# Optimization experiments

Hardware: AMD Instinct MI355X
Metric: run time of the kernel (lower is better)

The kernel has to match this reference:

```python
"""Hybrid backbone block for a diffusion / flow-matching generator over latent tokens.

Two trunk layers. Each layer: half-step SwiGLU FFN -> parallel token mixers (multi-scale pooling,
GQA with qk-RMSNorm and 2-D axial rotary, chunked spatial-gating MLP) merged by per-branch sigmoid
gates -> half-step SwiGLU FFN. Every sub-layer is pre-RMSNorm + adaLN (shift, scale, gate) from SiLU(c)
for latent tokens and from SiLU(c_ctx) for context tokens. Context tokens share the trunk weights and
form an un-noised prefix: they read only context tokens; latent tokens read all context keys in attention.

Inputs:  x (BATCH, SEQ, D_MODEL), c (BATCH, D_MODEL), ctx (BATCH, CTX_LEN, D_MODEL), c_ctx (D_MODEL,)
         plus per-layer weights stacked on a leading DEPTH axis.
Output:  (BATCH, SEQ, D_MODEL) latent stream after the final RMSNorm.
"""
import jax, jax.numpy as jnp
from jax import lax

D_MODEL = 1024
BATCH = 16
SEQ = 2048
DEPTH = 2

GRID_W = 64
CTX_LEN = 256
N_HEADS = 8
N_KV_HEADS = 2
HEAD_DIM = 64
ATTN_WIDTH = N_HEADS * HEAD_DIM
KV_WIDTH = N_KV_HEADS * HEAD_DIM
Q_BLOCK = 128
ROPE_THETA = 10000.0
POOL_WINDOWS = (2, 4, 8, 16)
POOL_GROUPS = 4
POOL_GROUP_DIM = 64
POOL_WIDTH = POOL_GROUPS * POOL_GROUP_DIM
SGU_GROUPS = 4
SGU_GROUP_DIM = 64
SGU_WIDTH = SGU_GROUPS * SGU_GROUP_DIM
CHUNK = 128
N_BRANCHES = 3
D_FF = 2816
EPS = 1e-6
N_MOD = 9
OFF_Q = 0
OFF_K = OFF_Q + ATTN_WIDTH
OFF_V = OFF_K + KV_WIDTH
OFF_POOL = OFF_V + KV_WIDTH
OFF_SGU = OFF_POOL + POOL_WIDTH
OFF_GATE = OFF_SGU + 2 * SGU_WIDTH
IN_COLS = OFF_GATE + N_BRANCHES * D_MODEL


def rms_norm(x, g):
    xf = x.astype(jnp.float32)
    y = xf * lax.rsqrt(jnp.mean(xf * xf, axis=-1, keepdims=True) + EPS)
    return (y * g.astype(jnp.float32)).astype(x.dtype)


def modulate(x, g, shift, scale):
    return rms_norm(x, g) * (1 + scale) + shift


def adaln(cond, w, b):
    mod = jax.nn.silu(cond) @ w + b
    return jnp.split(mod[..., None, :], N_MOD, axis=-1)


def swiglu(x, w13, w2):
    a, b = jnp.split(x @ w13, 2, axis=-1)
    return (jax.nn.silu(a) * b) @ w2


def split_cols(p):
    return (p[..., OFF_Q:OFF_K], p[..., OFF_K:OFF_V], p[..., OFF_V:OFF_POOL],
            p[..., OFF_POOL:OFF_SGU], p[..., OFF_SGU:OFF_GATE], p[..., OFF_GATE:IN_COLS])


def axial_rope_tables(L):
    rows = L // GRID_W
    row = jnp.broadcast_to(jnp.arange(rows, dtype=jnp.int32)[:, None], (rows, GRID_W)).reshape(-1)
    col = jnp.broadcast_to(jnp.arange(GRID_W, dtype=jnp.int32)[None, :], (rows, GRID_W)).reshape(-1)
    half = HEAD_DIM // 2
    inv_freq = ROPE_THETA ** (-jnp.arange(0, half, 2, dtype=jnp.float32) / half)
    ang = jnp.stack([row.astype(jnp.float32)[:, None] * inv_freq[None, :],
                     col.astype(jnp.float32)[:, None] * inv_freq[None, :]])
    return jnp.cos(ang), jnp.sin(ang)


def rope_1d(x, cos, sin):
    cos = cos.astype(x.dtype)[None, :, None, :]
    sin = sin.astype(x.dtype)[None, :, None, :]
    x1, x2 = jnp.split(x, 2, axis=-1)
    return jnp.concatenate([x1 * cos - x2 * sin, x2 * cos + x1 * sin], axis=-1)


def apply_axial_rope(x, cos, sin):
    xr, xc = jnp.split(x, 2, axis=-1)
    return jnp.concatenate([rope_1d(xr, cos[0], sin[0]), rope_1d(xc, cos[1], sin[1])], axis=-1)


def gqa_softmax(q, k, v):
    s = jnp.einsum('bqkgd,bskd->bkgqs', q, k).astype(jnp.float32) * (HEAD_DIM ** -0.5)
    p = jax.nn.softmax(s, axis=-1).astype(v.dtype)
    return jnp.einsum('bkgqs,bskd->bqkgd', p, v)


def latent_attention(q, k_lat, v_lat, k_ctx, v_ctx):
    B, L = q.shape[0], q.shape[1]
    G = N_HEADS // N_KV_HEADS
    k_all = jnp.concatenate([k_lat, k_ctx], axis=1)
    v_all = jnp.concatenate([v_lat, v_ctx], axis=1)
    nblk = L // Q_BLOCK
    qb = q.reshape(B, nblk, Q_BLOCK, N_KV_HEADS, G, HEAD_DIM).transpose(1, 0, 2, 3, 4, 5)
    out = lax.map(lambda qblk: gqa_softmax(qblk, k_all, v_all), qb)
    return out.transpose(1, 0, 2, 3, 4, 5).reshape(B, L, ATTN_WIDTH)


def context_attention(q, k, v):
    B, C = q.shape[0], q.shape[1]
    G = N_HEADS // N_KV_HEADS
    out = gqa_softmax(q.reshape(B, C, N_KV_HEADS, G, HEAD_DIM), k, v)
    return out.reshape(B, C, ATTN_WIDTH)


def pool_mix(x, w, scale):
    B, L = x.shape[0], x.shape[1]
    xg = x.reshape(B, L, POOL_GROUPS, POOL_GROUP_DIM)
    xf = xg.astype(jnp.float32)
    cs = jnp.concatenate([jnp.zeros((B, 1, POOL_GROUPS, POOL_GROUP_DIM), jnp.float32),
                          jnp.cumsum(xf, axis=1)], axis=1)
    t = jnp.arange(L, dtype=jnp.int32)
    means = []
    for gi, win in enumerate(POOL_WINDOWS):
        lo = jnp.clip(t - win // 2, 0, L)
        hi = jnp.clip(t + win // 2, 0, L)
        cnt = (hi - lo).astype(jnp.float32)[None, :, None]
        means.append((cs[:, hi, gi] - cs[:, lo, gi]) / cnt)
    pooled = (jnp.stack(means, axis=2) - xf).astype(x.dtype)
    y = jnp.einsum('blgc,gcd->blgd', pooled, w).reshape(B, L, POOL_WIDTH)
    return y * scale


def sgu_mix(uv, norm_g, w_s, b_s):
    B, L = uv.shape[0], uv.shape[1]
    u, v = jnp.split(jax.nn.gelu(uv), 2, axis=-1)
    v = rms_norm(v, norm_g)
    vc = v.reshape(B, L // CHUNK, CHUNK, SGU_GROUPS, SGU_GROUP_DIM)
    s = jnp.einsum('gts,bnsgc->bntgc', w_s, vc) + b_s.T[None, None, :, :, None]
    return u * s.reshape(B, L, SGU_WIDTH)


def merge_branches(pool_out, attn_out, sgu_out, gate_logits, w_br_pool, w_br_attn, w_br_sgu, w_out):
    g = jax.nn.sigmoid(gate_logits)
    merged = (g[..., :D_MODEL] * (pool_out @ w_br_pool)
              + g[..., D_MODEL:2 * D_MODEL] * (attn_out @ w_br_attn)
              + g[..., 2 * D_MODEL:] * (sgu_out @ w_br_sgu))
    return merged @ w_out


def setup_inputs(seed: int = 0) -> dict:
    key = jax.random.key(seed)
    ks = jax.random.split(key, 26)
    f32 = jnp.float32

    def nrm(k, shape, scale):
        return jax.random.normal(k, shape, f32) * scale

    def gain(k, shape):
        return 1.0 + 0.05 * jax.random.normal(k, shape, f32)

    D = D_MODEL
    return {
        'x': nrm(ks[0], (BATCH, SEQ, D), 1.0),
        'c': nrm(ks[1], (BATCH, D), 1.0),
        'ctx': nrm(ks[2], (BATCH, CTX_LEN, D), 1.0),
        'c_ctx': nrm(ks[3], (D,), 1.0),
        'w_ada': nrm(ks[4], (DEPTH, D, N_MOD * D), 0.5 * D ** -0.5),
        'b_ada': nrm(ks[5], (DEPTH, N_MOD * D), 0.02),
        'norm_ffn1': gain(ks[6], (DEPTH, D)),
        'ffn1_w13': nrm(ks[7], (DEPTH, D, 2 * D_FF), D ** -0.5),
        'ffn1_w2': nrm(ks[8], (DEPTH, D_FF, D), D_FF ** -0.5),
        'norm_mix': gain(ks[9], (DEPTH, D)),
        'w_in': nrm(ks[10], (DEPTH, D, IN_COLS), D ** -0.5),
        'q_norm': gain(ks[11], (DEPTH, HEAD_DIM)),
        'k_norm': gain(ks[12], (DEPTH, HEAD_DIM)),
        'pool_w': nrm(ks[13], (DEPTH, POOL_GROUPS, POOL_GROUP_DIM, POOL_GROUP_DIM), POOL_GROUP_DIM ** -0.5),
        'pool_scale': gain(ks[14], (DEPTH, POOL_WIDTH)),
        'sgu_norm': gain(ks[15], (DEPTH, SGU_WIDTH)),
        'sgu_w': nrm(ks[16], (DEPTH, SGU_GROUPS, CHUNK, CHUNK), CHUNK ** -0.5),
        'sgu_b': 1.0 + nrm(ks[17], (DEPTH, SGU_GROUPS, CHUNK), 0.02),
        'w_br_pool': nrm(ks[18], (DEPTH, POOL_WIDTH, D), POOL_WIDTH ** -0.5),
        'w_br_attn': nrm(ks[19], (DEPTH, ATTN_WIDTH, D), ATTN_WIDTH ** -0.5),
        'w_br_sgu': nrm(ks[20], (DEPTH, SGU_WIDTH, D), SGU_WIDTH ** -0.5),
        'w_out': nrm(ks[21], (DEPTH, D, D), D ** -0.5),
        'norm_ffn2': gain(ks[22], (DEPTH, D)),
        'ffn2_w13': nrm(ks[23], (DEPTH, D, 2 * D_FF), D ** -0.5),
        'ffn2_w2': nrm(ks[24], (DEPTH, D_FF, D), D_FF ** -0.5),
        'final_norm': gain(ks[25], (D,)),
    }


def reference(x, c, ctx, c_ctx, w_ada, b_ada, norm_ffn1, ffn1_w13, ffn1_w2, norm_mix, w_in,
              q_norm, k_norm, pool_w, pool_scale, sgu_norm, sgu_w, sgu_b, w_br_pool, w_br_attn,
              w_br_sgu, w_out, norm_ffn2, ffn2_w13, ffn2_w2, final_norm):
    B, L = x.shape[0], x.shape[1]
    C = ctx.shape[1]
    cos, sin = axial_rope_tables(L)
    h, hc = x, ctx
    for l in range(DEPTH):
        last = l == DEPTH - 1
        m = adaln(c, w_ada[l], b_ada[l])
        mc = adaln(c_ctx, w_ada[l], b_ada[l])

        h = h + 0.5 * m[2] * swiglu(modulate(h, norm_ffn1[l], m[0], m[1]), ffn1_w13[l], ffn1_w2[l])
        hc = hc + 0.5 * mc[2] * swiglu(modulate(hc, norm_ffn1[l], mc[0], mc[1]), ffn1_w13[l], ffn1_w2[l])

        hn = modulate(h, norm_mix[l], m[3], m[4])
        hnc = modulate(hc, norm_mix[l], mc[3], mc[4])
        q, k, v, pool_in, sgu_in, gate_logits = split_cols(hn @ w_in[l])
        q = apply_axial_rope(rms_norm(q.reshape(B, L, N_HEADS, HEAD_DIM), q_norm[l]), cos, sin)
        k = apply_axial_rope(rms_norm(k.reshape(B, L, N_KV_HEADS, HEAD_DIM), k_norm[l]), cos, sin)
        v = v.reshape(B, L, N_KV_HEADS, HEAD_DIM)
        if last:
            kv_c = hnc @ w_in[l][:, OFF_K:OFF_POOL]
            k_c, v_c = kv_c[..., :KV_WIDTH], kv_c[..., KV_WIDTH:]
        else:
            q_c, k_c, v_c, pool_c, sgu_c, gate_c = split_cols(hnc @ w_in[l])
        k_c = rms_norm(k_c.reshape(B, C, N_KV_HEADS, HEAD_DIM), k_norm[l])
        v_c = v_c.reshape(B, C, N_KV_HEADS, HEAD_DIM)

        attn = latent_attention(q, k, v, k_c, v_c)
        out = merge_branches(pool_mix(pool_in, pool_w[l], pool_scale[l]), attn,
                             sgu_mix(sgu_in, sgu_norm[l], sgu_w[l], sgu_b[l]), gate_logits,
                             w_br_pool[l], w_br_attn[l], w_br_sgu[l], w_out[l])
        h = h + m[5] * out

        if not last:
            q_c = rms_norm(q_c.reshape(B, C, N_HEADS, HEAD_DIM), q_norm[l])
            attn_c = context_attention(q_c, k_c, v_c)
            out_c = merge_branches(pool_mix(pool_c, pool_w[l], pool_scale[l]), attn_c,
                                   sgu_mix(sgu_c, sgu_norm[l], sgu_w[l], sgu_b[l]), gate_c,
                                   w_br_pool[l], w_br_attn[l], w_br_sgu[l], w_out[l])
            hc = hc + mc[5] * out_c
            hc = hc + 0.5 * mc[8] * swiglu(modulate(hc, norm_ffn2[l], mc[6], mc[7]), ffn2_w13[l], ffn2_w2[l])

        h = h + 0.5 * m[8] * swiglu(modulate(h, norm_ffn2[l], m[6], m[7]), ffn2_w13[l], ffn2_w2[l])
    return rms_norm(h, final_norm)
```

## Files before the change

kernel.hip:

```cpp
#include <hip/hip_runtime.h>
#include <hip/hip_cooperative_groups.h>
#include <cstdio>
#include <cstdint>
namespace cg = cooperative_groups;

#ifndef REPEAT_MASK
#define REPEAT_MASK 0
#endif
#ifndef EXTRA_BAR
#define EXTRA_BAR 0
#endif
#ifndef MK_ONE_LAUNCH
#define MK_ONE_LAUNCH 1
#endif

#define LAS __attribute__((address_space(3)))
typedef unsigned short bf16_t;
typedef short bf16x8 __attribute__((ext_vector_type(8)));
typedef float f32x4 __attribute__((ext_vector_type(4)));
typedef float f32x16 __attribute__((ext_vector_type(16)));
typedef unsigned u32x4 __attribute__((ext_vector_type(4)));
typedef unsigned u32x2 __attribute__((ext_vector_type(2)));
typedef float f32x2_t __attribute__((ext_vector_type(2)));
typedef __bf16 bf16x2_t __attribute__((ext_vector_type(2)));

constexpr int DM = 1024, NBATCH = 16, SEQ = 2048, CTXL = 256;
constexpr int TL = NBATCH * SEQ;
constexpr int TC = NBATCH * CTXL;
constexpr int TT = TL + TC;
constexpr int DFF = 2816, NIN = 4608, NPC = 1536, NGC = 3072, NMOD = 9 * DM;
constexpr int KVPOS = SEQ + CTXL;
constexpr float EPS = 1e-6f;
constexpr float QSCALE = 0.125f * 1.4426950408889634f;

constexpr size_t MiB = 1u << 20;
constexpr size_t al256(size_t x) { return (x + 255) & ~(size_t)255; }
constexpr size_t SZ_W13 = (size_t)2 * DFF * DM * 2, SZ_W2 = (size_t)DM * DFF * 2, SZ_WIN = (size_t)NIN * DM * 2, SZ_WSQ = (size_t)DM * DM * 2;
constexpr size_t WS_W13A = 0;
constexpr size_t WS_W2A = WS_W13A + SZ_W13;
constexpr size_t WS_WIN = WS_W2A + SZ_W2;
constexpr size_t WS_WCAT = WS_WIN + SZ_WIN;
constexpr size_t WS_WOUT = WS_WCAT + SZ_WSQ;
constexpr size_t WS_W13B = WS_WOUT + SZ_WSQ;
constexpr size_t WS_W2B = WS_W13B + SZ_W13;
constexpr size_t WS_SGUW = WS_W2B + SZ_W2;
constexpr size_t WS_MOD = al256(WS_SGUW + 4 * 128 * 128 * 2);
constexpr size_t WS_B13A = al256(WS_MOD + (size_t)2 * 17 * NMOD * 4);
constexpr size_t WS_BIN = al256(WS_B13A + (size_t)17 * 2 * DFF * 4);
constexpr size_t WS_B13B = al256(WS_BIN + (size_t)17 * NIN * 4);
// ... 53 lines not shown
        if (L < n1) {
            map_tile(L, u);
        } else if (L - n1 < n2) { u.pm = pm0_2 + (L - n1); u.pn = pn0_2; }
        else return false;
        if (nb == 3) { u.k0 = br * 256 + (br >> 1) * 256; u.nt = 4 + 4 * (br & 1); }
        else { u.k0 = 0; u.nt = ntk; }
        u.tag = (nb == 3) ? br : 0; u.te = 0;
        return true;
    }
};
__device__ __forceinline__ TileSched make_sched(int nM1, int nN1, int K) {
    TileSched s; s.c = blockIdx.x; s.G = gridDim.x; s.nM1 = nM1; s.nN1 = nN1; s.n1 = nM1 * nN1; s.pn0_1 = 0; s.n2 = 0; s.pm0_2 = 0; s.pn0_2 = 0; s.nb = 1;
    s.ntk = K / BK; s.sk = 0; s.P = 1; s.R = 0; s.s = 0; s.e = 0; s.ttot = 0; s.slots = nullptr; s.flags = nullptr; s.epoch = 0; return s;
}
__device__ __forceinline__ TileSched make_streamk(int nM1, int nN1, int K, float* slots, unsigned* flags, unsigned epoch) {
    TileSched s = make_sched(nM1, nN1, K);
    s.sk = 1; s.P = K / (2 * BK); s.R = s.n1 / s.G; s.ttot = (s.n1 - s.R * s.G) * s.P;
    s.s = (int)((long long)s.c * s.ttot / s.G); s.e = (int)((long long)(s.c + 1) * s.ttot / s.G);
    s.slots = slots; s.flags = flags; s.epoch = epoch;
    return s;
}

__device__ __forceinline__ int unit_mb(const Unit& u) { return u.pm < 128 ? (u.pm >> 3) : 16; }

struct EpiSwiGLU {
    bf16_t* act; const float* bias; const float* ssq;
    __device__ __forceinline__ void operator()(f32x4 (&acc)[2][2][4][2], const Unit& u, int wr, int wc, int fr, int fq) const {
        const int mb = unit_mb(u);
        const float* bp = bias + (size_t)mb * (2 * DFF) + u.pn * 256 + wc * 32 + 8 * fq;
        f32x4 ba[2], bb[2];
#pragma unroll
        for (int n = 0; n < 2; ++n) { ba[n] = *(const f32x4*)(bp + 4 * n); bb[n] = *(const f32x4*)(bp + 128 + 4 * n); }
        const int row0 = u.pm * 256 + wr * 64 + fr;
        bf16_t* op = act + (size_t)row0 * DFF + u.pn * 128 + wc * 32 + 8 * fq;
#pragma unroll
        for (int ai = 0; ai < 2; ++ai)
#pragma unroll
            for (int m = 0; m < 4; ++m) {
                const int ro = ai * 128 + m * 16;
                const float r = __builtin_amdgcn_rsqf(ssq[row0 + ro] * (1.f / DM) + EPS);
                f32x4 a0 = acc[ai][0][m][0] * r + ba[0], a1 = acc[ai][0][m][1] * r + ba[1], b0 = acc[ai][1][m][0] * r + bb[0], b1 = acc[ai][1][m][1] * r + bb[1];
                f32x4 o0, o1;
#pragma unroll
                for (int i = 0; i < 4; ++i) { o0[i] = a0[i] * b0[i] * sigm(a0[i]); o1[i] = a1[i] * b1[i] * sigm(a1[i]); }
                u32x4 w; w.x = cvtpk(o0[0], o0[1]); w.y = cvtpk(o0[2], o0[3]); w.z = cvtpk(o1[0], o1[1]); w.w = cvtpk(o1[2], o1[3]);
                *(u32x4*)(op + (size_t)ro * DFF) = w;
            }
    }
};
struct EpiIn {
    bf16_t* P; bf16_t* G; const float* bias; const float* ssq;
    __device__ __forceinline__ void operator()(f32x4 (&acc)[2][2][4][2], const Unit& u, int wr, int wc, int fr, int fq) const {
        const int mb = unit_mb(u);
        const int colt = u.pn * 256, cw = wc * 32 + 8 * fq;
        const float* bp = bias + (size_t)mb * NIN + colt + cw;
        f32x4 bv[2][2];
#pragma unroll
        for (int bj = 0; bj < 2; ++bj)
#pragma unroll
            for (int n = 0; n < 2; ++n) bv[bj][n] = *(const f32x4*)(bp + bj * 128 + 4 * n);
        const int row0 = u.pm * 256 + wr * 64 + fr;
        const bool gate = u.pn >= 6;
        bf16_t* base = gate ? G + (size_t)row0 * NGC + (colt - NPC) + cw : P + (size_t)row0 * NPC + colt + cw;
        const size_t ld = gate ? NGC : NPC;
#pragma unroll
        for (int ai = 0; ai < 2; ++ai)
#pragma unroll
            for (int m = 0; m < 4; ++m) {
                const int ro = ai * 128 + m * 16;
                const float r = __builtin_amdgcn_rsqf(ssq[row0 + ro] * (1.f / DM) + EPS);
#pragma unroll
                for (int bj = 0; bj < 2; ++bj) {
                    f32x4 v0 = acc[ai][bj][m][0] * r + bv[bj][0], v1 = acc[ai][bj][m][1] * r + bv[bj][1];
                    if (gate) {
#pragma unroll
                        for (int i = 0; i < 4; ++i) { v0[i] = sigm(v0[i]); v1[i] = sigm(v1[i]); }
                    }
                    u32x4 w; w.x = cvtpk(v0[0], v0[1]); w.y = cvtpk(v0[2], v0[3]); w.z = cvtpk(v1[0], v1[1]); w.w = cvtpk(v1[2], v1[3]);
                    *(u32x4*)(base + (size_t)ro * ld + bj * 128) = w;
                }
            }
    }
};
struct EpiRes {
    uintptr_t hin_l, hin_cd, hout_l, hout_cd; const float* gate; float coef; const float* nrm; const float* scl; float* ssq; bf16_t* Ap; int dry;
    __device__ __forceinline__ void operator()(f32x4 (&acc)[2][2][4][2], const Unit& u, int wr, int wc, int fr, int fq) const {
        const int mb = unit_mb(u);
        const bool lat = u.pm < 128;
        uintptr_t hin_l = this->hin_l, hin_cd = this->hin_cd, hout_l = this->hout_l, hout_cd = this->hout_cd; const float* gate = this->gate; float coef = this->coef;
        const float* nrm = this->nrm; const float* scl = this->scl; float* ssq = this->ssq; bf16_t* Ap = this->Ap;
        hin_l = uni64(hin_l); hin_cd = uni64(hin_cd); hout_l = uni64(hout_l); hout_cd = uni64(hout_cd); gate = (const float*)uni64((uintptr_t)gate); coef = __uint_as_float(__builtin_amdgcn_readfirstlane(__float_as_uint(coef)));
        nrm = (const float*)uni64((uintptr_t)nrm); scl = (const float*)uni64((uintptr_t)scl); ssq = (float*)uni64((uintptr_t)ssq); Ap = (bf16_t*)uni64((uintptr_t)Ap);
        const int col0 = u.pn * 256 + wc * 32 + 8 * fq, row0 = u.pm * 256 + wr * 64 + fr, rowl = lat ? row0 : row0 - TL;
        const float* hi = (const float*)(hin_l + (lat ? (uintptr_t)0 : hin_cd)) + (size_t)rowl * DM + col0;
        float* ho = (float*)(hout_l + (lat ? (uintptr_t)0 : hout_cd)) + (size_t)rowl * DM + col0;
        f32x4 gc[2][2], gs[2][2];
#pragma unroll
        for (int bj = 0; bj < 2; ++bj)
#pragma unroll
            for (int n = 0; n < 2; ++n) {
                gc[bj][n] = *(const f32x4*)(gate + (size_t)mb * NMOD + col0 + 128 * bj + 4 * n) * (dry ? 0.f : coef);
                if (Ap) gs[bj][n] = *(const f32x4*)(nrm + col0 + 128 * bj + 4 * n) * (*(const f32x4*)(scl + (size_t)mb * NMOD + col0 + 128 * bj + 4 * n) + 1.f);
                else gs[bj][n] = (f32x4){0.f, 0.f, 0.f, 0.f};
            }
#pragma unroll
        for (int ai = 0; ai < 2; ++ai)
#pragma unroll
            for (int m = 0; m < 4; ++m) {
                const int ro = ai * 128 + m * 16; const size_t off = (size_t)ro * DM;
                float ss = 0.f;
#pragma unroll
                for (int bj = 0; bj < 2; ++bj) {
                    f32x4 h0 = *(const f32x4*)(hi + off + 128 * bj), h1 = *(const f32x4*)(hi + off + 128 * bj + 4);
                    h0 += gc[bj][0] * acc[ai][bj][m][0]; h1 += gc[bj][1] * acc[ai][bj][m][1];
                    *(f32x4*)(ho + off + 128 * bj) = h0; *(f32x4*)(ho + off + 128 * bj + 4) = h1;
                    ss += (h0[0] * h0[0] + h0[1] * h0[1]) + (h0[2] * h0[2] + h0[3] * h0[3]) + (h1[0] * h1[0] + h1[1] * h1[1]) + (h1[2] * h1[2] + h1[3] * h1[3]);
                    if (Ap) { const f32x4 a0 = h0 * gs[bj][0], a1 = h1 * gs[bj][1];
                        u32x4 w; w.x = cvtpk(a0[0], a0[1]); w.y = cvtpk(a0[2], a0[3]); w.z = cvtpk(a1[0], a1[1]); w.w = cvtpk(a1[2], a1[3]);
                        *(u32x4*)(Ap + (size_t)(row0 + ro) * DM + col0 + 128 * bj) = w; }
                }
                ss += __shfl_xor(ss, 16); ss += __shfl_xor(ss, 32);
                if (fq == 0) atomicAdd(ssq + row0 + ro, dry ? 0.f : ss);
            }
    }
};
struct EpiMerge {
    const bf16_t* G; bf16_t* Mg;
    __device__ __forceinline__ void operator()(f32x4 (&acc)[2][2][4][2], const Unit& u, int wr, int wc, int fr, int fq) const {
        const int br = u.tag, col0 = u.pn * 256 + wc * 32 + 8 * fq, row0 = u.pm * 256 + wr * 64 + fr;
#pragma unroll
        for (int ai = 0; ai < 2; ++ai)
#pragma unroll
            for (int m = 0; m < 4; ++m) {
                const int row = row0 + ai * 128 + m * 16;
#pragma unroll
                for (int bj = 0; bj < 2; ++bj) {
                    const bf16_t* gp = G + (size_t)row * NGC + br * 1024 + col0 + 128 * bj;
                    const u32x4 g = *(const u32x4*)gp;
                    f32x4 s0 = (f32x4){bflo(g.x), bfhi(g.x), bflo(g.y), bfhi(g.y)}, s1 = (f32x4){bflo(g.z), bfhi(g.z), bflo(g.w), bfhi(g.w)};
                    if (br < 2) {
                        const u32x4 h = *(const u32x4*)(gp + 1024);
                        const f32x4 d0 = (f32x4){bflo(h.x), bfhi(h.x), bflo(h.y), bfhi(h.y)}, d1 = (f32x4){bflo(h.z), bfhi(h.z), bflo(h.w), bfhi(h.w)};
#pragma unroll
                        for (int i = 0; i < 4; ++i) { s0[i] *= frcp(fmaxf(d0[i], 1e-20f)); s1[i] *= frcp(fmaxf(d1[i], 1e-20f)); }
                        acc[ai][bj][m][0] *= s0; acc[ai][bj][m][1] *= s1;
                    } else {
                        const f32x4 v0 = acc[ai][bj][m][0] * s0, v1 = acc[ai][bj][m][1] * s1;
                        u32x4 w; w.x = cvtpk(v0[0], v0[1]); w.y = cvtpk(v0[2], v0[3]); w.z = cvtpk(v1[0], v1[1]); w.w = cvtpk(v1[2], v1[3]);
                        *(u32x4*)(Mg + (size_t)row * DM + col0 + 128 * bj) = w;
                    }
                }
            }
    }
};

template <class Epi>
__device__ __forceinline__ void gemm_phase(const int tid, LAS unsigned char* lds, const bf16_t* Ab, int lda, const bf16_t* Bb, int ldb, const TileSched& S, const Epi& E) {
    const int wid = __builtin_amdgcn_readfirstlane(tid >> 6), lane = tid & 63, wr = wid >> 2, wc = wid & 3, fr = lane & 15, fq = lane >> 4;
    unsigned voffA[2], voffB[2];
#pragma unroll
    for (int i = 0; i < 2; ++i) { int R, C; stage_rc(tid * 16 + i * 8192, R, C); const int Rb = (R & ~31) + perm32(R & 31);
        voffA[i] = (unsigned)(R * lda + C) * 2u; voffB[i] = (unsigned)(Rb * ldb + C) * 2u; }
    const size_t kstep = (size_t)(BK * 2);
    const size_t hsA = (size_t)HALF * lda * 2, hsB = (size_t)HALF * ldb * 2;
    const unsigned ldsw = (unsigned)wid * 1024u;
    const int aoff = lds_byte(wr * 64 + fr, fq * 8), boff = lds_byte(wc * 32 + fr, fq * 8);
#define PG8_SA(b, h) (((b) * 2 + (h)) * HTB)
#define PG8_SB(b, h) ((4 + (b) * 2 + (h)) * HTB)
#define PG8_STAGE(bufoff, gbase, voff) do { _Pragma("unroll") for (int _i = 0; _i < 2; ++_i) \
        __builtin_amdgcn_global_load_lds((const unsigned*)((const char*)(gbase) + (voff)[_i]), (LAS unsigned*)(lds + (bufoff) + ldsw + _i * 8192), 16, 0, 0); } while (0)
#define PG8_LDA(dst, b, h) do { _Pragma("unroll") for (int m = 0; m < 4; ++m) _Pragma("unroll") for (int k = 0; k < 2; ++k) dst[m][k] = *(const LAS bf16x8*)(lds + PG8_SA(b, h) + aoff + m * 2048 + k * 1024); } while (0)
#define PG8_LDB(dst, b, h) do { _Pragma("unroll") for (int n = 0; n < 2; ++n) _Pragma("unroll") for (int k = 0; k < 2; ++k) dst[n][k] = *(const LAS bf16x8*)(lds + PG8_SB(b, h) + boff + n * 2048 + k * 1024); } while (0)
#define PG8_MMA(ai, bj, At, Bt) do { __builtin_amdgcn_s_setprio(1); _Pragma("unroll") for (int m = 0; m < 4; ++m) _Pragma("unroll") for (int n = 0; n < 2; ++n) _Pragma("unroll") for (int k = 0; k < 2; ++k) \
        acc[ai][bj][m][n] = __builtin_amdgcn_mfma_f32_16x16x32_bf16(Bt[n][k], At[m][k], acc[ai][bj][m][n], 0, 0, 0); __builtin_amdgcn_s_setprio(0); } while (0)
#define PG8_WAIT_V(n) asm volatile("s_waitcnt vmcnt(" #n ")" ::: "memory")
#define PG8_WAIT_L(n) asm volatile("s_waitcnt lgkmcnt(" #n ")" ::: "memory")
#define PG8_BAR __builtin_amdgcn_s_barrier()
#define PG8_SCHED __builtin_amdgcn_sched_barrier(0)
    Unit cur, nxt; int ui = 0;
    if (!S.next(0, cur)) return;
    f32x4 acc[2][2][4][2];
#pragma unroll
    for (int a = 0; a < 2; ++a)
#pragma unroll
        for (int b = 0; b < 2; ++b)
// ... 318 lines not shown
                for (int i = 0; i < 4; ++i) { y[i] = x[i] * rinv * g0[i]; y[4 + i] = x[4 + i] * rinv * g1[i]; }
                const int t = R & (SEQ - 1);
                const int half = l8 >> 2, second = (l8 >> 1) & 1, fi0 = (l8 & 1) * 8;
                const f32x4* rp = (const f32x4*)(rope + ((size_t)t * 32 + half * 16 + fi0) * 2);
                f32x4 cs[4];
                if (lat) {
#pragma unroll
                    for (int i = 0; i < 4; ++i) cs[i] = rp[i];
                }
#pragma unroll
                for (int i = 0; i < 8; ++i) {
                    const float partner = __shfl_xor(y[i], 2);
                    if (lat) { const float cv = cs[i >> 1][(i & 1) * 2], sv = cs[i >> 1][(i & 1) * 2 + 1];
                        o[i] = second ? (y[i] * cv + partner * sv) : (y[i] * cv - partner * sv); }
                    else o[i] = y[i];
                }
                const float sc = isq ? QSCALE : 1.f;
                u32x4 w; w.x = cvtpk(o[0] * sc, o[1] * sc); w.y = cvtpk(o[2] * sc, o[3] * sc); w.z = cvtpk(o[4] * sc, o[5] * sc); w.w = cvtpk(o[6] * sc, o[7] * sc);
                bf16_t* dst = isq ? Bcat + (size_t)R * DM + 256 + hh * 64 + l8 * 8 : kbuf + (size_t)R * 128 + (hh - 8) * 64 + l8 * 8;
                *(u32x4*)dst = w;
            }
        }
    }
}

__device__ __forceinline__ void attn_phase(const int tid, const Args& a, int l, unsigned char* lds, int dry) {
    const int lane = tid & 63, w = tid >> 6, q32 = lane & 31, hi = lane >> 5;
    bf16_t* Bcat = (bf16_t*)(a.ws + WS_AP); const bf16_t* kbuf = (const bf16_t*)(a.ws + WS_KB); const bf16_t* Vt = (const bf16_t*)(a.ws + WS_VT);
    const int G = gridDim.x, c = blockIdx.x;
    const int per = (512 + G - 1) / G;
    const int nlat = (c * per >= 512) ? 0 : ((c + 1) * per > 512 ? 512 - c * per : per);
    const int nctx = (l == 0 && c < 64) ? (64 - c + G - 1) / G : 0;
    const int kr = tid >> 3, kc = tid & 7;
    for (int ui = 0; ui < nlat + nctx; ++ui) {
        int b, kvh, qrow0, jt0, NT;
        if (ui < nlat) { const int u = c * per + ui; const int bk = u >> 4, qb = u & 15; b = bk >> 1; kvh = bk & 1; qrow0 = b * SEQ + qb * 128; jt0 = 0; NT = 36; }
        else { const int u = c + (ui - nlat) * G; const int bk = u >> 1, qb = u & 1; b = bk >> 1; kvh = bk & 1; qrow0 = TL + b * CTXL + qb * 128; jt0 = 32; NT = 4; }
        const int head = kvh * 4 + (w >> 1); const int myrow = qrow0 + 64 * (w & 1) + q32;
        bf16_t* qp = Bcat + (size_t)myrow * DM + 256 + head * 64;
        bf16x8 qf[2][4];
#pragma unroll
        for (int sb = 0; sb < 2; ++sb)
#pragma unroll
            for (int ds = 0; ds < 4; ++ds) qf[sb][ds] = *(const bf16x8*)(qp + (size_t)sb * 32 * DM + 16 * ds + hi * 8);
        const bf16_t* vsrc = Vt + ((size_t)(b * 2 + kvh) * 64 + kr) * KVPOS + kc * 8;
#define KSRC(jt) (kbuf + (size_t)(((jt) < 32 ? b * SEQ + 64 * (jt) : TL + b * CTXL + 64 * ((jt) - 32)) + kr) * 128 + kvh * 64 + kc * 8)
        u32x4 kreg = *(const u32x4*)KSRC(jt0), vreg = *(const u32x4*)(vsrc + 64 * jt0);
        *(u32x4*)(lds + kr * 144 + kc * 16) = kreg; *(u32x4*)(lds + 18432 + kr * 144 + kc * 16) = vreg;
        __syncthreads();
        f32x16 o0[2], o1[2];
        float mrun[2], lrun[2];
#pragma unroll
        for (int sb = 0; sb < 2; ++sb) { mrun[sb] = -1e30f; lrun[sb] = 0.f;
#pragma unroll
            for (int r = 0; r < 16; ++r) { o0[sb][r] = 0.f; o1[sb][r] = 0.f; } }
        for (int j = 0; j < NT; ++j) {
            if (j + 1 < NT) { kreg = *(const u32x4*)KSRC(jt0 + j + 1); vreg = *(const u32x4*)(vsrc + 64 * (jt0 + j + 1)); }
            const unsigned char* Kb = lds + (j & 1) * 9216; const unsigned char* Vb = lds + 18432 + (j & 1) * 9216;
            f32x16 p0[2], p1[2];
#pragma unroll
            for (int sb = 0; sb < 2; ++sb)
#pragma unroll
                for (int r = 0; r < 16; ++r) { p0[sb][r] = 0.f; p1[sb][r] = 0.f; }
#pragma unroll
            for (int ds = 0; ds < 4; ++ds) {
                const bf16x8 k0 = *(const bf16x8*)(Kb + q32 * 144 + ds * 32 + hi * 16);
                const bf16x8 k1 = *(const bf16x8*)(Kb + (32 + q32) * 144 + ds * 32 + hi * 16);
#pragma unroll
                for (int sb = 0; sb < 2; ++sb) {
                    p0[sb] = __builtin_amdgcn_mfma_f32_32x32x16_bf16(k0, qf[sb][ds], p0[sb], 0, 0, 0);
                    p1[sb] = __builtin_amdgcn_mfma_f32_32x32x16_bf16(k1, qf[sb][ds], p1[sb], 0, 0, 0);
                }
            }
            u32x4 pw[2][4];
#pragma unroll
            for (int sb = 0; sb < 2; ++sb) {
                float mx = fmaxf(p0[sb][0], p1[sb][0]);
#pragma unroll
                for (int r = 1; r < 16; ++r) mx = fmaxf(mx, fmaxf(p0[sb][r], p1[sb][r]));
                mx = fmaxf(mx, __shfl_xor(mx, 32));
                const float mnew = fmaxf(mrun[sb], mx); const float alpha = __builtin_amdgcn_exp2f(mrun[sb] - mnew); mrun[sb] = mnew;
                float ls = 0.f;
#pragma unroll
                for (int r = 0; r < 16; ++r) { p0[sb][r] = __builtin_amdgcn_exp2f(p0[sb][r] - mnew); p1[sb][r] = __builtin_amdgcn_exp2f(p1[sb][r] - mnew); ls += p0[sb][r] + p1[sb][r]; }
                lrun[sb] = lrun[sb] * alpha + ls;
#pragma unroll
                for (int r = 0; r < 16; ++r) { o0[sb][r] *= alpha; o1[sb][r] *= alpha; }
                pw[sb][0] = (u32x4){cvtpk(p0[sb][0], p0[sb][1]), cvtpk(p0[sb][2], p0[sb][3]), cvtpk(p0[sb][4], p0[sb][5]), cvtpk(p0[sb][6], p0[sb][7])};
                pw[sb][1] = (u32x4){cvtpk(p0[sb][8], p0[sb][9]), cvtpk(p0[sb][10], p0[sb][11]), cvtpk(p0[sb][12], p0[sb][13]), cvtpk(p0[sb][14], p0[sb][15])};
                pw[sb][2] = (u32x4){cvtpk(p1[sb][0], p1[sb][1]), cvtpk(p1[sb][2], p1[sb][3]), cvtpk(p1[sb][4], p1[sb][5]), cvtpk(p1[sb][6], p1[sb][7])};
                pw[sb][3] = (u32x4){cvtpk(p1[sb][8], p1[sb][9]), cvtpk(p1[sb][10], p1[sb][11]), cvtpk(p1[sb][12], p1[sb][13]), cvtpk(p1[sb][14], p1[sb][15])};
            }
#pragma unroll
            for (int s = 0; s < 4; ++s) {
                const bf16x8 v0 = *(const bf16x8*)(Vb + q32 * 144 + s * 32 + hi * 16);
                const bf16x8 v1 = *(const bf16x8*)(Vb + (32 + q32) * 144 + s * 32 + hi * 16);
#pragma unroll
                for (int sb = 0; sb < 2; ++sb) {
                    const bf16x8 pa = __builtin_bit_cast(bf16x8, pw[sb][s]);
                    o0[sb] = __builtin_amdgcn_mfma_f32_32x32x16_bf16(v0, pa, o0[sb], 0, 0, 0);
                    o1[sb] = __builtin_amdgcn_mfma_f32_32x32x16_bf16(v1, pa, o1[sb], 0, 0, 0);
                }
            }
            if (j + 1 < NT) { unsigned char* Kn = lds + ((j + 1) & 1) * 9216; *(u32x4*)(Kn + kr * 144 + kc * 16) = kreg; *(u32x4*)(Kn + 18432 + kr * 144 + kc * 16) = vreg; }
            __syncthreads();
        }
#undef KSRC
#pragma unroll
        for (int sb = 0; sb < 2; ++sb) {
            float lt = lrun[sb]; lt += __shfl_xor(lt, 32);
            const float inv = 1.f / lt;
            bf16_t* op = qp + (size_t)sb * 32 * DM;
#pragma unroll
            for (int rg = 0; rg < 4; ++rg) {
                u32x2 w0; w0.x = cvtpk(o0[sb][4 * rg] * inv, o0[sb][4 * rg + 1] * inv); w0.y = cvtpk(o0[sb][4 * rg + 2] * inv, o0[sb][4 * rg + 3] * inv);
                u32x2 w1; w1.x = cvtpk(o1[sb][4 * rg] * inv, o1[sb][4 * rg + 1] * inv); w1.y = cvtpk(o1[sb][4 * rg + 2] * inv, o1[sb][4 * rg + 3] * inv);
                if (!dry) { *(u32x2*)(op + 8 * rg + 4 * hi) = w0; *(u32x2*)(op + 32 + 8 * rg + 4 * hi) = w1; }
            }
        }
    }
}

__global__ void __launch_bounds__(512, 2) fwd_megakernel(Args a) {
    extern __shared__ __attribute__((aligned(16))) unsigned char lds[];
    cg::grid_group grid = cg::this_grid();
    unsigned char* ws = a.ws;
    float* modraw = (float*)(ws + WS_MOD);
    float* ssq = (float*)(ws + WS_SSQ);
    bf16_t* Ap = (bf16_t*)(ws + WS_AP);
    float* hctx = (float*)(ws + WS_HCTX);
    LAS unsigned char* ldsl = (LAS unsigned char*)lds;

    int second = 0; unsigned nbar = 0;
    for (int ph = a.ph_lo; ph < a.ph_hi; ++ph) {
        int tid = threadIdx.x; asm volatile("" : "+v"(tid));
        const int lane = tid & 63, wave = tid >> 6;
        int kind;
        { const int sp_ = ph < 11 ? ph - 2 : ph - 13;
          kind = (ph == 0 || ph == 1 || ph == 11 || ph == 12) ? 0 : (ph == 22 ? 7 : ((sp_ == 0 || sp_ == 7) ? 1 : ((sp_ == 1 || sp_ == 6 || sp_ == 8) ? 2 : (sp_ == 2 ? 3 : (sp_ == 3 ? 4 : (sp_ == 4 ? 5 : 6)))))); }
        const int dry = (REPEAT_MASK != 0) && ((REPEAT_MASK >> kind) & 1) && !second;
        if (ph == 0 || ph == 11) {
          if (ph == 0) {
            for (int i = blockIdx.x * 512 + tid; i < 6 * TT; i += gridDim.x * 512) ssq[TT + i] = 0.f;
            {
                float* rope = (float*)(ws + WS_ROPE);
                for (int i = blockIdx.x * 512 + tid; i < SEQ * 32; i += gridDim.x * 512) {
                    const int t = i >> 5, j = i & 31, fi = j & 15; const float pos = (float)((j < 16) ? (t >> 6) : (t & 63));
                    const float invf = __builtin_amdgcn_exp2f(-(float)fi * (13.287712379549449f / 16.f));
                    const float ang = pos * invf;
                    rope[2 * i] = __cosf(ang); rope[2 * i + 1] = __sinf(ang);
                }
            }
            {
                float* sc = (float*)lds;
                float* red = (float*)(lds + 69632);
                for (int i = tid; i < 17 * DM; i += 512) { const int mb = i >> 10, k = i & 1023; const float cv = mb < 16 ? a.in[I_C][mb * DM + k] : a.in[I_CCTX][k]; sc[i] = cv * sigm(cv); }
                __syncthreads();
                for (int item = blockIdx.x; item < 288; item += gridDim.x) {
                    const int l = item / 144, n0 = (item - l * 144) * 64;
                    const float* wp = a.in[I_WADA] + ((size_t)l * DM + wave * 128) * NMOD + n0 + lane;
                    float acc[17];
#pragma unroll
                    for (int mb = 0; mb < 17; ++mb) acc[mb] = 0.f;
#pragma unroll 16
                    for (int k = 0; k < 128; ++k) { const float wv = wp[(size_t)k * NMOD];
#pragma unroll
                        for (int mb = 0; mb < 17; ++mb) acc[mb] += sc[mb * DM + wave * 128 + k] * wv; }
#pragma unroll
// ... 47 lines not shown
                pg8::gemm_phase(tid, ldsl, Ap, DM, (const bf16_t*)(ws + (f1 ? WS_W13A : WS_W13B)), DM, S, E);
            } else if (sp == 1 || sp == 8 || sp == 6) {
                const int nM = (sp == 1 || l == 0) ? nMall : nMlat;
                const int j = sp == 1 ? 0 : (sp == 6 ? 1 : 2);
                const bool lastg = (l == 1 && sp == 8);
                const int ln = (sp == 8) ? l + 1 : l, jn = (sp == 8) ? 0 : j + 1;
                const float* nrm = lastg ? nullptr : (jn == 0 ? a.in[I_NFFN1] : (jn == 1 ? a.in[I_NMIX] : a.in[I_NFFN2])) + (size_t)ln * DM;
                const float* scl = lastg ? nullptr : modraw + (size_t)ln * 17 * NMOD + (3 * jn + 1) * DM;
                float* ssqn = ssq + (size_t)(3 * l + j + 1) * TT;
                pg8::EpiRes E{(uintptr_t)hin_l, (uintptr_t)hin_c - (uintptr_t)hin_l, (uintptr_t)a.out, (uintptr_t)hctx - (uintptr_t)a.out, modl + (3 * j + 2) * DM, sp == 6 ? 1.0f : 0.5f, nrm, scl, ssqn, lastg ? nullptr : Ap, dry};
                const bool wo = sp == 6; const int Kd = wo ? DM : DFF;
                pg8::TileSched S = wo ? pg8::make_sched(nM, DM / 256, Kd) : pg8::make_streamk(nM, DM / 256, Kd, (float*)(ws + WS_P), (unsigned*)(ws + WS_CTL) + 64, (unsigned)(ph + 1));
                pg8::gemm_phase(tid, ldsl, (const bf16_t*)(ws + (wo ? WS_P : WS_G)), Kd, (const bf16_t*)(ws + (wo ? WS_WOUT : (sp == 1 ? WS_W2A : WS_W2B))), Kd, S, E);
            } else if (sp == 2) {
                pg8::TileSched S = pg8::make_sched(l == 0 ? nMall : nMlat, NIN / 256, DM);
                if (l == 1) { S.n2 = TC / 256; S.pm0_2 = nMlat; S.pn0_2 = 2; }
                pg8::EpiIn E{(bf16_t*)(ws + WS_P), (bf16_t*)(ws + WS_G), (const float*)(ws + WS_BIN), ssq + (size_t)(3 * l + 1) * TT};
                pg8::gemm_phase(tid, ldsl, Ap, DM, (const bf16_t*)(ws + WS_WIN), DM, S, E);
            } else if (sp == 3) {
                post_phase(tid, a, l, lds);
            } else if (sp == 4) {
                attn_phase(tid, a, l, lds, dry);
            } else if (sp == 5) {
                pg8::TileSched S = pg8::make_sched(l == 0 ? nMall : nMlat, DM / 256, DM);
                S.nb = 3;
                pg8::EpiMerge E{(const bf16_t*)(ws + WS_G), (bf16_t*)(ws + WS_P)};
                pg8::gemm_phase(tid, ldsl, Ap, DM, (const bf16_t*)(ws + WS_WCAT), DM, S, E);
            }
        }
        if (REPEAT_MASK != 0) { if (dry) { second = 1; --ph; __syncthreads(); continue; } second = 0; }
        if (ph + 1 < a.ph_hi) {
            asm volatile("s_waitcnt vmcnt(0) lgkmcnt(0)" ::: "memory");
            __syncthreads();
            if (ph == a.ph_lo) { if (threadIdx.x == 0) __builtin_amdgcn_fence(__ATOMIC_RELEASE, "agent"); grid.sync(); if (threadIdx.x == 0) __builtin_amdgcn_fence(__ATOMIC_ACQUIRE, "agent"); }
            else {
              for (int bb = 0; bb <= EXTRA_BAR; ++bb) {
                if (threadIdx.x == 0) {
                    unsigned* ctr = (unsigned*)(ws + WS_CTL);
                    __builtin_amdgcn_fence(__ATOMIC_RELEASE, "agent");
                    __hip_atomic_fetch_add(ctr, 1u, __ATOMIC_RELAXED, __HIP_MEMORY_SCOPE_AGENT);
                    ++nbar;
                    const unsigned target = nbar * gridDim.x;
                    while (__hip_atomic_load(ctr, __ATOMIC_RELAXED, __HIP_MEMORY_SCOPE_AGENT) < target) __builtin_amdgcn_s_sleep(2);
                    __builtin_amdgcn_fence(__ATOMIC_ACQUIRE, "agent");
                }
                if (EXTRA_BAR) { asm volatile("s_waitcnt vmcnt(0)" ::: "memory"); __syncthreads(); }
              }
            }
            asm volatile("s_waitcnt vmcnt(0)" ::: "memory");
            __syncthreads();
        }
    }
}

extern "C" void kernel_launch(void* const* d_in, const int* in_sizes, int n_in, void* d_out, int out_size, void* d_ws, size_t ws_size, hipStream_t stream) {
    static int grid = 0;
    if (grid == 0) {
        if (n_in != 26 || out_size != TL * DM || ws_size < WS_END) { fprintf(stderr, "kernel_launch: unexpected shapes (n_in %d out %d ws %zu need %zu)\n", n_in, out_size, ws_size, (size_t)WS_END); grid = -1; return; }
        int dev = 0, cus = 0, per_cu = 0;
        if (hipGetDevice(&dev) != hipSuccess || hipDeviceGetAttribute(&cus, hipDeviceAttributeMultiprocessorCount, dev) != hipSuccess) { grid = -1; return; }
        if (hipFuncSetAttribute((const void*)fwd_megakernel, hipFuncAttributeMaxDynamicSharedMemorySize, LDS_BYTES) != hipSuccess) { fprintf(stderr, "kernel_launch: hipFuncSetAttribute failed\n"); grid = -1; return; }
        if (hipOccupancyMaxActiveBlocksPerMultiprocessor(&per_cu, (const void*)fwd_megakernel, 512, LDS_BYTES) != hipSuccess || per_cu < 1) per_cu = 1;
        (void)hipGetLastError();
        grid = cus * per_cu;
    }
    if (grid < 0) return;
    Args a{};
    for (int i = 0; i < 26; ++i) a.in[i] = (const float*)d_in[i];
    a.out = (float*)d_out; a.ws = (unsigned char*)d_ws;
#if MK_ONE_LAUNCH
// ... 13 lines not shown
```

Baseline: 5.407 ms.

## Drop online-softmax max tracking via static bound shift; batch epilogue loads

```diff
diff --git a/kernel.hip b/kernel.hip
--- a/kernel.hip
+++ b/kernel.hip
@@ -15,6 +15,7 @@
 #endif
 
 #define LAS __attribute__((address_space(3)))
+#define GAS __attribute__((address_space(1)))
 typedef unsigned short bf16_t;
 typedef short bf16x8 __attribute__((ext_vector_type(8)));
 typedef float f32x4 __attribute__((ext_vector_type(4)));
@@ -134,19 +135,22 @@
 #pragma unroll
         for (int n = 0; n < 2; ++n) { ba[n] = *(const f32x4*)(bp + 4 * n); bb[n] = *(const f32x4*)(bp + 128 + 4 * n); }
         const int row0 = u.pm * 256 + wr * 64 + fr;
-        bf16_t* op = act + (size_t)row0 * DFF + u.pn * 128 + wc * 32 + 8 * fq;
+        GAS bf16_t* op = (GAS bf16_t*)act + (size_t)row0 * DFF + u.pn * 128 + wc * 32 + 8 * fq;
+        float rs[8];
+#pragma unroll
+        for (int g = 0; g < 8; ++g) rs[g] = ((const GAS float*)ssq)[row0 + (g >> 2) * 128 + (g & 3) * 16];
 #pragma unroll
         for (int ai = 0; ai < 2; ++ai)
 #pragma unroll
             for (int m = 0; m < 4; ++m) {
                 const int ro = ai * 128 + m * 16;
-                const float r = __builtin_amdgcn_rsqf(ssq[row0 + ro] * (1.f / DM) + EPS);
+                const float r = __builtin_amdgcn_rsqf(rs[ai * 4 + m] * (1.f / DM) + EPS);
                 f32x4 a0 = acc[ai][0][m][0] * r + ba[0], a1 = acc[ai][0][m][1] * r + ba[1], b0 = acc[ai][1][m][0] * r + bb[0], b1 = acc[ai][1][m][1] * r + bb[1];
                 f32x4 o0, o1;
 #pragma unroll
                 for (int i = 0; i < 4; ++i) { o0[i] = a0[i] * b0[i] * sigm(a0[i]); o1[i] = a1[i] * b1[i] * sigm(a1[i]); }
                 u32x4 w; w.x = cvtpk(o0[0], o0[1]); w.y = cvtpk(o0[2], o0[3]); w.z = cvtpk(o1[0], o1[1]); w.w = cvtpk(o1[2], o1[3]);
-                *(u32x4*)(op + (size_t)ro * DFF) = w;
+                *(GAS u32x4*)(op + (size_t)ro * DFF) = w;
             }
     }
 };
@@ -163,14 +167,17 @@
             for (int n = 0; n < 2; ++n) bv[bj][n] = *(const f32x4*)(bp + bj * 128 + 4 * n);
         const int row0 = u.pm * 256 + wr * 64 + fr;
         const bool gate = u.pn >= 6;
-        bf16_t* base = gate ? G + (size_t)row0 * NGC + (colt - NPC) + cw : P + (size_t)row0 * NPC + colt + cw;
+        GAS bf16_t* base = gate ? (GAS bf16_t*)G + (size_t)row0 * NGC + (colt - NPC) + cw : (GAS bf16_t*)P + (size_t)row0 * NPC + colt + cw;
         const size_t ld = gate ? NGC : NPC;
+        float rs[8];
+#pragma unroll
+        for (int g = 0; g < 8; ++g) rs[g] = ((const GAS float*)ssq)[row0 + (g >> 2) * 128 + (g & 3) * 16];
 #pragma unroll
         for (int ai = 0; ai < 2; ++ai)
 #pragma unroll
             for (int m = 0; m < 4; ++m) {
                 const int ro = ai * 128 + m * 16;
-                const float r = __builtin_amdgcn_rsqf(ssq[row0 + ro] * (1.f / DM) + EPS);
+                const float r = __builtin_amdgcn_rsqf(rs[ai * 4 + m] * (1.f / DM) + EPS);
 #pragma unroll
                 for (int bj = 0; bj < 2; ++bj) {
                     f32x4 v0 = acc[ai][bj][m][0] * r + bv[bj][0], v1 = acc[ai][bj][m][1] * r + bv[bj][1];
@@ -179,7 +186,7 @@
                         for (int i = 0; i < 4; ++i) { v0[i] = sigm(v0[i]); v1[i] = sigm(v1[i]); }
                     }
                     u32x4 w; w.x = cvtpk(v0[0], v0[1]); w.y = cvtpk(v0[2], v0[3]); w.z = cvtpk(v1[0], v1[1]); w.w = cvtpk(v1[2], v1[3]);
-                    *(u32x4*)(base + (size_t)ro * ld + bj * 128) = w;
+                    *(GAS u32x4*)(base + (size_t)ro * ld + bj * 128) = w;
                 }
             }
     }
@@ -194,54 +201,69 @@
         hin_l = uni64(hin_l); hin_cd = uni64(hin_cd); hout_l = uni64(hout_l); hout_cd = uni64(hout_cd); gate = (const float*)uni64((uintptr_t)gate); coef = __uint_as_float(__builtin_amdgcn_readfirstlane(__float_as_uint(coef)));
         nrm = (const float*)uni64((uintptr_t)nrm); scl = (const float*)uni64((uintptr_t)scl); ssq = (float*)uni64((uintptr_t)ssq); Ap = (bf16_t*)uni64((uintptr_t)Ap);
         const int col0 = u.pn * 256 + wc * 32 + 8 * fq, row0 = u.pm * 256 + wr * 64 + fr, rowl = lat ? row0 : row0 - TL;
-        const float* hi = (const float*)(hin_l + (lat ? (uintptr_t)0 : hin_cd)) + (size_t)rowl * DM + col0;
-        float* ho = (float*)(hout_l + (lat ? (uintptr_t)0 : hout_cd)) + (size_t)rowl * DM + col0;
+        const GAS float* hi = (const GAS float*)(hin_l + (lat ? (uintptr_t)0 : hin_cd)) + (size_t)rowl * DM + col0;
+        GAS float* ho = (GAS float*)(hout_l + (lat ? (uintptr_t)0 : hout_cd)) + (size_t)rowl * DM + col0;
         f32x4 gc[2][2], gs[2][2];
 #pragma unroll
         for (int bj = 0; bj < 2; ++bj)
 #pragma unroll
             for (int n = 0; n < 2; ++n) {
-                gc[bj][n] = *(const f32x4*)(gate + (size_t)mb * NMOD + col0 + 128 * bj + 4 * n) * (dry ? 0.f : coef);
-                if (Ap) gs[bj][n] = *(const f32x4*)(nrm + col0 + 128 * bj + 4 * n) * (*(const f32x4*)(scl + (size_t)mb * NMOD + col0 + 128 * bj + 4 * n) + 1.f);
+                gc[bj][n] = *(const GAS f32x4*)(gate + (size_t)mb * NMOD + col0 + 128 * bj + 4 * n) * (dry ? 0.f : coef);
+                if (Ap) gs[bj][n] = *(const GAS f32x4*)(nrm + col0 + 128 * bj + 4 * n) * (*(const GAS f32x4*)(scl + (size_t)mb * NMOD + col0 + 128 * bj + 4 * n) + 1.f);
                 else gs[bj][n] = (f32x4){0.f, 0.f, 0.f, 0.f};
             }
 #pragma unroll
         for (int ai = 0; ai < 2; ++ai)
 #pragma unroll
-            for (int m = 0; m < 4; ++m) {
+          for (int mh = 0; mh < 2; ++mh) {
+            f32x4 hv[2][2][2];
+#pragma unroll
+            for (int m2 = 0; m2 < 2; ++m2)
+#pragma unroll
+                for (int bj = 0; bj < 2; ++bj) { const size_t off = (size_t)(ai * 128 + (mh * 2 + m2) * 16) * DM + 128 * bj;
+                    hv[m2][bj][0] = *(const GAS f32x4*)(hi + off); hv[m2][bj][1] = *(const GAS f32x4*)(hi + off + 4); }
+#pragma unroll
+            for (int m2 = 0; m2 < 2; ++m2) {
+                const int m = mh * 2 + m2;
                 const int ro = ai * 128 + m * 16; const size_t off = (size_t)ro * DM;
                 float ss = 0.f;
 #pragma unroll
                 for (int bj = 0; bj < 2; ++bj) {
-                    f32x4 h0 = *(const f32x4*)(hi + off + 128 * bj), h1 = *(const f32x4*)(hi + off + 128 * bj + 4);
-                    h0 += gc[bj][0] * acc[ai][bj][m][0]; h1 += gc[bj][1] * acc[ai][bj][m][1];
-                    *(f32x4*)(ho + off + 128 * bj) = h0; *(f32x4*)(ho + off + 128 * bj + 4) = h1;
+                    const f32x4 h0 = hv[m2][bj][0] + gc[bj][0] * acc[ai][bj][m][0], h1 = hv[m2][bj][1] + gc[bj][1] * acc[ai][bj][m][1];
+                    *(GAS f32x4*)(ho + off + 128 * bj) = h0; *(GAS f32x4*)(ho + off + 128 * bj + 4) = h1;
                     ss += (h0[0] * h0[0] + h0[1] * h0[1]) + (h0[2] * h0[2] + h0[3] * h0[3]) + (h1[0] * h1[0] + h1[1] * h1[1]) + (h1[2] * h1[2] + h1[3] * h1[3]);
                     if (Ap) { const f32x4 a0 = h0 * gs[bj][0], a1 = h1 * gs[bj][1];
                         u32x4 w; w.x = cvtpk(a0[0], a0[1]); w.y = cvtpk(a0[2], a0[3]); w.z = cvtpk(a1[0], a1[1]); w.w = cvtpk(a1[2], a1[3]);
-                        *(u32x4*)(Ap + (size_t)(row0 + ro) * DM + col0 + 128 * bj) = w; }
+                        *(GAS u32x4*)((GAS bf16_t*)Ap + (size_t)(row0 + ro) * DM + col0 + 128 * bj) = w; }
                 }
                 ss += __shfl_xor(ss, 16); ss += __shfl_xor(ss, 32);
                 if (fq == 0) atomicAdd(ssq + row0 + ro, dry ? 0.f : ss);
             }
+          }
     }
 };
 struct EpiMerge {
     const bf16_t* G; bf16_t* Mg;
     __device__ __forceinline__ void operator()(f32x4 (&acc)[2][2][4][2], const Unit& u, int wr, int wc, int fr, int fq) const {
         const int br = u.tag, col0 = u.pn * 256 + wc * 32 + 8 * fq, row0 = u.pm * 256 + wr * 64 + fr;
-#pragma unroll
-        for (int ai = 0; ai < 2; ++ai)
+        const GAS bf16_t* g0 = (const GAS bf16_t*)G + (size_t)row0 * NGC + br * 1024 + col0;
+#pragma unroll
+        for (int ai = 0; ai < 2; ++ai) {
+            u32x4 gv[4][2], hv[4][2];
+#pragma unroll
+            for (int m = 0; m < 4; ++m)
+#pragma unroll
+                for (int bj = 0; bj < 2; ++bj) { const GAS bf16_t* gp = g0 + (size_t)(ai * 128 + m * 16) * NGC + 128 * bj;
+                    gv[m][bj] = *(const GAS u32x4*)gp; hv[m][bj] = (br < 2) ? *(const GAS u32x4*)(gp + 1024) : (u32x4){0u, 0u, 0u, 0u}; }
 #pragma unroll
             for (int m = 0; m < 4; ++m) {
                 const int row = row0 + ai * 128 + m * 16;
 #pragma unroll
                 for (int bj = 0; bj < 2; ++bj) {
-                    const bf16_t* gp = G + (size_t)row * NGC + br * 1024 + col0 + 128 * bj;
-                    const u32x4 g = *(const u32x4*)gp;
+                    const u32x4 g = gv[m][bj];
                     f32x4 s0 = (f32x4){bflo(g.x), bfhi(g.x), bflo(g.y), bfhi(g.y)}, s1 = (f32x4){bflo(g.z), bfhi(g.z), bflo(g.w), bfhi(g.w)};
                     if (br < 2) {
-                        const u32x4 h = *(const u32x4*)(gp + 1024);
+                        const u32x4 h = hv[m][bj];
                         const f32x4 d0 = (f32x4){bflo(h.x), bfhi(h.x), bflo(h.y), bfhi(h.y)}, d1 = (f32x4){bflo(h.z), bfhi(h.z), bflo(h.w), bfhi(h.w)};
 #pragma unroll
                         for (int i = 0; i < 4; ++i) { s0[i] *= frcp(fmaxf(d0[i], 1e-20f)); s1[i] *= frcp(fmaxf(d1[i], 1e-20f)); }
@@ -249,10 +271,11 @@
                     } else {
                         const f32x4 v0 = acc[ai][bj][m][0] * s0, v1 = acc[ai][bj][m][1] * s1;
                         u32x4 w; w.x = cvtpk(v0[0], v0[1]); w.y = cvtpk(v0[2], v0[3]); w.z = cvtpk(v1[0], v1[1]); w.w = cvtpk(v1[2], v1[3]);
-                        *(u32x4*)(Mg + (size_t)row * DM + col0 + 128 * bj) = w;
+                        *(GAS u32x4*)((GAS bf16_t*)Mg + (size_t)row * DM + col0 + 128 * bj) = w;
                     }
                 }
             }
+        }
     }
 };
 
@@ -637,6 +660,11 @@
     const int nlat = (c * per >= 512) ? 0 : ((c + 1) * per > 512 ? 512 - c * per : per);
     const int nctx = (l == 0 && c < 64) ? (64 - c + G - 1) / G : 0;
     const int kr = tid >> 3, kc = tid & 7;
+    float sshift;
+    { float gq = 0.f, gk = 0.f; const float* qn = a.in[I_QN] + l * 64; const float* kn = a.in[I_KN] + l * 64;
+      for (int i = 0; i < 64; ++i) { gq = fmaxf(gq, fabsf(qn[i])); gk = fmaxf(gk, fabsf(kn[i])); }
+      const float sbound = QSCALE * 64.f * 1.02f * gq * gk; sshift = sbound > 64.f ? sbound - 64.f : 0.f; }
+    const bool use_shift = __builtin_amdgcn_readfirstlane(__float_as_uint(sshift)) != 0u;
     for (int ui = 0; ui < nlat + nctx; ++ui) {
         int b, kvh, qrow0, jt0, NT;
         if (ui < nlat) { const int u = c * per + ui; const int bk = u >> 4, qb = u & 15; b = bk >> 1; kvh = bk & 1; qrow0 = b * SEQ + qb * 128; jt0 = 0; NT = 36; }
@@ -654,9 +682,9 @@
         *(u32x4*)(lds + kr * 144 + kc * 16) = kreg; *(u32x4*)(lds + 18432 + kr * 144 + kc * 16) = vreg;
         __syncthreads();
         f32x16 o0[2], o1[2];
-        float mrun[2], lrun[2];
-#pragma unroll
-        for (int sb = 0; sb < 2; ++sb) { mrun[sb] = -1e30f; lrun[sb] = 0.f;
+        float lrun[2];
+#pragma unroll
+        for (int sb = 0; sb < 2; ++sb) { lrun[sb] = 0.f;
 #pragma unroll
             for (int r = 0; r < 16; ++r) { o0[sb][r] = 0.f; o1[sb][r] = 0.f; } }
         for (int j = 0; j < NT; ++j) {
@@ -677,20 +705,19 @@
                     p1[sb] = __builtin_amdgcn_mfma_f32_32x32x16_bf16(k1, qf[sb][ds], p1[sb], 0, 0, 0);
                 }
             }
+            if (use_shift) {
+#pragma unroll
+                for (int sb = 0; sb < 2; ++sb)
+#pragma unroll
+                    for (int r = 0; r < 16; ++r) { p0[sb][r] -= sshift; p1[sb][r] -= sshift; }
+            }
             u32x4 pw[2][4];
 #pragma unroll
             for (int sb = 0; sb < 2; ++sb) {
-                float mx = fmaxf(p0[sb][0], p1[sb][0]);
-#pragma unroll
-                for (int r = 1; r < 16; ++r) mx = fmaxf(mx, fmaxf(p0[sb][r], p1[sb][r]));
-                mx = fmaxf(mx, __shfl_xor(mx, 32));
-                const float mnew = fmaxf(mrun[sb], mx); const float alpha = __builtin_amdgcn_exp2f(mrun[sb] - mnew); mrun[sb] = mnew;
                 float ls = 0.f;
 #pragma unroll
-                for (int r = 0; r < 16; ++r) { p0[sb][r] = __builtin_amdgcn_exp2f(p0[sb][r] - mnew); p1[sb][r] = __builtin_amdgcn_exp2f(p1[sb][r] - mnew); ls += p0[sb][r] + p1[sb][r]; }
-                lrun[sb] = lrun[sb] * alpha + ls;
-#pragma unroll
-                for (int r = 0; r < 16; ++r) { o0[sb][r] *= alpha; o1[sb][r] *= alpha; }
+                for (int r = 0; r < 16; ++r) { p0[sb][r] = __builtin_amdgcn_exp2f(p0[sb][r]); p1[sb][r] = __builtin_amdgcn_exp2f(p1[sb][r]); ls += p0[sb][r] + p1[sb][r]; }
+                lrun[sb] += ls;
                 pw[sb][0] = (u32x4){cvtpk(p0[sb][0], p0[sb][1]), cvtpk(p0[sb][2], p0[sb][3]), cvtpk(p0[sb][4], p0[sb][5]), cvtpk(p0[sb][6], p0[sb][7])};
                 pw[sb][1] = (u32x4){cvtpk(p0[sb][8], p0[sb][9]), cvtpk(p0[sb][10], p0[sb][11]), cvtpk(p0[sb][12], p0[sb][13]), cvtpk(p0[sb][14], p0[sb][15])};
                 pw[sb][2] = (u32x4){cvtpk(p1[sb][0], p1[sb][1]), cvtpk(p1[sb][2], p1[sb][3]), cvtpk(p1[sb][4], p1[sb][5]), cvtpk(p1[sb][6], p1[sb][7])};
@@ -737,8 +764,9 @@
     LAS unsigned char* ldsl = (LAS unsigned char*)lds;
 
     int second = 0; unsigned nbar = 0;
+    const int wave_s = __builtin_amdgcn_readfirstlane((int)threadIdx.x >> 6);
     for (int ph = a.ph_lo; ph < a.ph_hi; ++ph) {
-        int tid = threadIdx.x; asm volatile("" : "+v"(tid));
+        int tid = wave_s * 64 + (int)__builtin_amdgcn_mbcnt_hi(~0u, __builtin_amdgcn_mbcnt_lo(~0u, 0u)); asm volatile("" : "+v"(tid));
         const int lane = tid & 63, wave = tid >> 6;
         int kind;
         { const int sp_ = ph < 11 ? ph - 2 : ph - 13;
@@ -852,10 +880,10 @@
         if (ph + 1 < a.ph_hi) {
             asm volatile("s_waitcnt vmcnt(0) lgkmcnt(0)" ::: "memory");
             __syncthreads();
-            if (ph == a.ph_lo) { if (threadIdx.x == 0) __builtin_amdgcn_fence(__ATOMIC_RELEASE, "agent"); grid.sync(); if (threadIdx.x == 0) __builtin_amdgcn_fence(__ATOMIC_ACQUIRE, "agent"); }
+            if (ph == a.ph_lo) { if (tid == 0) __builtin_amdgcn_fence(__ATOMIC_RELEASE, "agent"); grid.sync(); if (tid == 0) __builtin_amdgcn_fence(__ATOMIC_ACQUIRE, "agent"); }
             else {
               for (int bb = 0; bb <= EXTRA_BAR; ++bb) {
-                if (threadIdx.x == 0) {
+                if (tid == 0) {
                     unsigned* ctr = (unsigned*)(ws + WS_CTL);
                     __builtin_amdgcn_fence(__ATOMIC_RELEASE, "agent");
                     __hip_atomic_fetch_add(ctr, 1u, __ATOMIC_RELAXED, __HIP_MEMORY_SCOPE_AGENT);
```

Result: faster. 5.207 ms (-3.7%).
